# Optimization experiments

Hardware: AMD Instinct MI355X
Metric: run time of the kernel (lower is better)

Reference implementation:

```python
import jax, jax.numpy as jnp
from jax import lax

D_MODEL = 1024
BATCH = 2
SEQ = 8192
DEPTH = 2

CTX_LEN = 256
GRID_W = 64
ROPE_THETA = 10000.0
NORM_EPS = 1e-6

RET_HEADS = 4
RET_DK = 32
RET_DV = 64
RET_CHUNK = 128
RET_WIDTH = RET_HEADS * RET_DV
MLA_HEADS = 8
MLA_Q_RANK = 384
MLA_KV_RANK = 256
MLA_NOPE = 64
MLA_ROPE = 32
MLA_DV = 64
MLA_SCALE = (MLA_NOPE + MLA_ROPE) ** -0.5
ATTN_BLOCK = 128
MLA_WIDTH = MLA_HEADS * MLA_DV
POOL_WINDOWS = (2, 4, 8, 16)
POOL_GROUP = 64
POOL_WIDTH = 4 * POOL_GROUP

MIX_WIDTH = RET_WIDTH + MLA_WIDTH + POOL_WIDTH
IN_SECTIONS = (RET_HEADS * RET_DK, RET_HEADS * RET_DK, RET_WIDTH, RET_WIDTH,
               MLA_Q_RANK, MLA_KV_RANK, MLA_ROPE, POOL_WIDTH)
IN_WIDTH = 2 * RET_HEADS * RET_DK + 2 * RET_WIDTH + MLA_Q_RANK + MLA_KV_RANK + MLA_ROPE + POOL_WIDTH

D_FF = 2816
CONV_WIDTH = 3


def rms_norm(x, g):
    xf = x.astype(jnp.float32)
    y = xf * lax.rsqrt(jnp.mean(xf * xf, axis=-1, keepdims=True) + NORM_EPS)
    return (y * g.astype(jnp.float32)).astype(x.dtype)


def modulate(h, shift, scale):
    return h * (1.0 + scale) + shift


def split_in_proj(p):
    offs = []
    acc = 0
    for s in IN_SECTIONS[:-1]:
        acc += s
        offs.append(acc)
    return jnp.split(p, offs, axis=-1)


def split_heads(t, n_heads):
    B, T, _ = t.shape
    return t.reshape(B, T, n_heads, -1).transpose(0, 2, 1, 3)


def merge_heads(t):
    B, H, T, d = t.shape
    return t.transpose(0, 2, 1, 3).reshape(B, T, H * d)


def axial_rope_tables(rows, rot_dim):
    row = jnp.repeat(jnp.arange(rows, dtype=jnp.float32), GRID_W)
    col = jnp.tile(jnp.arange(GRID_W, dtype=jnp.float32), rows)
    n_freq = rot_dim // 4
    inv = ROPE_THETA ** (-jnp.arange(n_freq, dtype=jnp.float32) / n_freq)
    ang = jnp.concatenate([row[:, None] * inv, col[:, None] * inv], axis=-1)
    return jnp.cos(ang), jnp.sin(ang)


def apply_rope(x, cos, sin):
    xf = x.astype(jnp.float32)
    h = xf.shape[-1] // 2
    x1, x2 = xf[..., :h], xf[..., h:]
    return jnp.concatenate([x1 * cos - x2 * sin, x2 * cos + x1 * sin], axis=-1).astype(x.dtype)


def retention_chunkwise(q, k, v, log_g, s0, include_diag):
    B, H, T, _ = q.shape
    dv = v.shape[-1]
    n = T // RET_CHUNK
    idx = jnp.arange(RET_CHUNK, dtype=jnp.float32)
    diff = idx[:, None] - idx[None, :]
    mask = diff >= (0.0 if include_diag else 1.0)
    dmat = jnp.where(mask, jnp.exp(log_g[:, None, None] * jnp.maximum(diff, 0.0)), 0.0)
    q_dec = jnp.exp(log_g[:, None] * (idx + 1.0))[:, :, None]
    k_dec = jnp.exp(log_g[:, None] * (RET_CHUNK - 1.0 - idx))[:, :, None]
    c_dec = jnp.exp(log_g * RET_CHUNK)[:, None, None]

    def chunks(t):
        return jnp.moveaxis(t.reshape(B, H, n, RET_CHUNK, t.shape[-1]), 2, 0)

    def step(s, inp):
        qi, ki, vi = inp
        a = jnp.einsum('bhqd,bhkd->bhqk', qi, ki) * dmat
        o = jnp.einsum('bhqk,bhkv->bhqv', a, vi) + jnp.einsum('bhqd,bhdv->bhqv', qi * q_dec, s)
        s = s * c_dec + jnp.einsum('bhkd,bhkv->bhdv', ki * k_dec, vi)
        return s, o

    _, o = lax.scan(step, s0, (chunks(q), chunks(k), chunks(v)))
    return jnp.moveaxis(o, 0, 2).reshape(B, H, T, dv)


def retention_mixer(lat, ctx, decay_f, decay_b, cos, sin, with_ctx_out):
    log_gf = jax.nn.log_sigmoid(decay_f.astype(jnp.float32))
    log_gb = jax.nn.log_sigmoid(decay_b.astype(jnp.float32))

    def ret_q(q, rotate):
        q = split_heads(q, RET_HEADS).astype(jnp.float32)
        return apply_rope(q, cos, sin) if rotate else q

    def ret_kv(k, v, rotate):
        k = split_heads(k, RET_HEADS).astype(jnp.float32) * (RET_DK ** -0.5)
        if rotate:
            k = apply_rope(k, cos, sin)
        return k, split_heads(v, RET_HEADS).astype(jnp.float32)

    def bidir(q, k, v, s_f, s_b):
        fwd = retention_chunkwise(q, k, v, log_gf, s_f, True)
        bwd = retention_chunkwise(jnp.flip(q, 2), jnp.flip(k, 2), jnp.flip(v, 2), log_gb, s_b, False)
        return fwd + jnp.flip(bwd, 2)

    def finish(o, g):
        o = o * lax.rsqrt(jnp.mean(o * o, axis=-1, keepdims=True) + NORM_EPS)
        return (merge_heads(o) * jax.nn.silu(g.astype(jnp.float32))).astype(g.dtype)

    kc, vc = ret_kv(ctx[1], ctx[2], False)
    tc = kc.shape[2]
    m = jnp.arange(tc, dtype=jnp.float32)
    s_f = jnp.einsum('bhmd,bhme->bhde', kc * jnp.exp(log_gf[:, None] * (tc - 1.0 - m))[:, :, None], vc)
    s_b = jnp.einsum('bhmd,bhme->bhde', kc * jnp.exp(log_gb[:, None] * m)[:, :, None], vc)

    ql = ret_q(lat[0], True)
    kl, vl = ret_kv(lat[1], lat[2], True)
    y_lat = finish(bidir(ql, kl, vl, s_f, s_b), lat[3])
    y_ctx = None
    if with_ctx_out:
        z = jnp.zeros_like(s_f)
        y_ctx = finish(bidir(ret_q(ctx[0], False), kc, vc, z, z), ctx[3])
    return y_lat, y_ctx


def mla_attend(qn, qr, kn, kr, v):
    s = jnp.einsum('bhqd,bhkd->bhqk', qn, kn) + jnp.einsum('bhqr,bkr->bhqk', qr, kr)
    p = jax.nn.softmax(s.astype(jnp.float32) * MLA_SCALE, axis=-1)
    return jnp.einsum('bhqk,bhkd->bhqd', p.astype(v.dtype), v)


def mla_mixer(lat, ctx, q_norm_g, w_uq, kv_norm_g, w_ukv, cos, sin, with_ctx_out):

    def queries(cq, rotate):
        B, T, _ = cq.shape
        q = (rms_norm(cq, q_norm_g) @ w_uq).reshape(B, T, MLA_HEADS, MLA_NOPE + MLA_ROPE).transpose(0, 2, 1, 3)
        qn, qr = q[..., :MLA_NOPE], q[..., MLA_NOPE:]
        return qn, (apply_rope(qr, cos, sin) if rotate else qr)

    def keys_values(ckv, kr, rotate):
        B, T, _ = ckv.shape
        kv = (rms_norm(ckv, kv_norm_g) @ w_ukv).reshape(B, T, MLA_HEADS, MLA_NOPE + MLA_DV).transpose(0, 2, 1, 3)
        kr = apply_rope(kr, cos, sin) if rotate else kr
        return kv[..., :MLA_NOPE], kr, kv[..., MLA_NOPE:]

    kn_c, kr_c, v_c = keys_values(ctx[1], ctx[2], False)
    kn_l, kr_l, v_l = keys_values(lat[1], lat[2], True)
    kn = jnp.concatenate([kn_c, kn_l], axis=2)
    kr = jnp.concatenate([kr_c, kr_l], axis=1)
    v = jnp.concatenate([v_c, v_l], axis=2)

    qn, qr = queries(lat[0], True)
    B, H, T, _ = qn.shape
    nb = T // ATTN_BLOCK

    def blocks(t):
        return jnp.moveaxis(t.reshape(B, H, nb, ATTN_BLOCK, t.shape[-1]), 2, 0)

    o = lax.map(lambda qb: mla_attend(qb[0], qb[1], kn, kr, v), (blocks(qn), blocks(qr)))
    y_lat = merge_heads(jnp.moveaxis(o, 0, 2).reshape(B, H, T, MLA_DV))
    y_ctx = None
    if with_ctx_out:
        qn_c, qr_c = queries(ctx[0], False)
        y_ctx = merge_heads(mla_attend(qn_c, qr_c, kn_c, kr_c, v_c))
    return y_lat, y_ctx


def pool_mixer(x, pool_w, pool_scale):
    B, T, _ = x.shape
    xf = x.astype(jnp.float32)
    cs = jnp.pad(jnp.cumsum(xf, axis=1), ((0, 0), (1, 0), (0, 0)))
    t = jnp.arange(T)
    parts = []
    for gi, w in enumerate(POOL_WINDOWS):
        sl = slice(gi * POOL_GROUP, (gi + 1) * POOL_GROUP)
        lo = jnp.clip(t - w // 2, 0, T)
        hi = jnp.clip(t + w - w // 2, 0, T)
        csg = cs[:, :, sl]
        mean = (csg[:, hi] - csg[:, lo]) / (hi - lo).astype(jnp.float32)[None, :, None]
        parts.append(mean - xf[:, :, sl])
    d = jnp.stack(parts, axis=2)
    y = jnp.einsum('btgc,gcd->btgd', d, pool_w.astype(jnp.float32)).reshape(B, T, POOL_WIDTH)
    return (y * pool_scale.astype(jnp.float32)).astype(x.dtype)


def conv_ffn(h, w_up, conv_w, conv_b, w_down):
    u = h @ w_up
    up = jnp.pad(u, ((0, 0), (1, 1), (0, 0)))
    u = up[:, :-2] * conv_w[0] + up[:, 1:-1] * conv_w[1] + up[:, 2:] * conv_w[2] + conv_b
    a, b = jnp.split(u, 2, axis=-1)
    return (jax.nn.silu(a) * b) @ w_down


def trunk_layer(x, xc, mod, mod_c, norm1_g, w_in, ret_decay_f, ret_decay_b, mla_q_norm_g, w_uq,
                mla_kv_norm_g, w_ukv, pool_w, pool_scale, w_out, norm2_g, w_up, conv_w, conv_b, w_down,
                cos_r, sin_r, cos_m, sin_m, with_ctx_out):
    sh1, sc1, g1, sh2, sc2, g2 = jnp.split(mod, 6, axis=-1)
    sh1c, sc1c, g1c, sh2c, sc2c, g2c = jnp.split(mod_c, 6, axis=-1)
    p = split_in_proj(modulate(rms_norm(x, norm1_g), sh1, sc1) @ w_in)
    pc = split_in_proj(modulate(rms_norm(xc, norm1_g), sh1c, sc1c) @ w_in)

    y_ret, y_ret_c = retention_mixer((p[0], p[1], p[2], p[3]), (pc[0], pc[1], pc[2], pc[3]),
                                     ret_decay_f, ret_decay_b, cos_r, sin_r, with_ctx_out)
    y_mla, y_mla_c = mla_mixer((p[4], p[5], p[6]), (pc[4], pc[5], pc[6]), mla_q_norm_g, w_uq,
                               mla_kv_norm_g, w_ukv, cos_m, sin_m, with_ctx_out)
    y_pool = pool_mixer(p[7], pool_w, pool_scale)

    x = x + g1 * (jnp.concatenate([y_ret, y_mla, y_pool], axis=-1) @ w_out)
    x = x + g2 * conv_ffn(modulate(rms_norm(x, norm2_g), sh2, sc2), w_up, conv_w, conv_b, w_down)
    if with_ctx_out:
        y_pool_c = pool_mixer(pc[7], pool_w, pool_scale)
        xc = xc + g1c * (jnp.concatenate([y_ret_c, y_mla_c, y_pool_c], axis=-1) @ w_out)
        xc = xc + g2c * conv_ffn(modulate(rms_norm(xc, norm2_g), sh2c, sc2c), w_up, conv_w, conv_b, w_down)
    return x, xc


def setup_inputs(seed: int = 0) -> dict:
    key = jax.random.key(seed)
    ks = jax.random.split(key, 24)
    f32 = jnp.float32
    L = DEPTH

    def nrm(k, shape, scale):
        return jax.random.normal(k, shape, f32) * scale

    def gain(k, shape):
        return 1.0 + 0.02 * jax.random.normal(k, shape, f32)

    heads = jnp.arange(RET_HEADS, dtype=f32)
    decay_logit = jnp.log(jnp.exp2(5.0 + heads) - 1.0)
    return {
        'x': nrm(ks[0], (BATCH, SEQ, D_MODEL), 1.0),
        'c': nrm(ks[1], (BATCH, D_MODEL), 1.0),
        'ctx': nrm(ks[2], (BATCH, CTX_LEN, D_MODEL), 1.0),
        'c_ctx': nrm(ks[3], (D_MODEL,), 1.0),
        'w_mod': nrm(ks[4], (L, D_MODEL, 6 * D_MODEL), 0.5 * D_MODEL ** -0.5),
        'b_mod': nrm(ks[5], (L, 6 * D_MODEL), 0.01),
        'norm1_g': gain(ks[6], (L, D_MODEL)),
        'w_in': nrm(ks[7], (L, D_MODEL, IN_WIDTH), D_MODEL ** -0.5),
        'ret_decay_f': decay_logit + nrm(ks[8], (L, RET_HEADS), 0.1),
        'ret_decay_b': decay_logit + nrm(ks[9], (L, RET_HEADS), 0.1),
        'mla_q_norm_g': gain(ks[10], (L, MLA_Q_RANK)),
        'w_uq': nrm(ks[11], (L, MLA_Q_RANK, MLA_HEADS * (MLA_NOPE + MLA_ROPE)), MLA_Q_RANK ** -0.5),
        'mla_kv_norm_g': gain(ks[12], (L, MLA_KV_RANK)),
# ... rest of the reference not shown
```

## Files before the change

### kernel.hip

```cpp
#include <hip/hip_runtime.h>
#include <hip/hip_cooperative_groups.h>
#include <cstdio>
#include <cstdint>
namespace cg = cooperative_groups;

#ifndef MK_MULTI
#define MK_MULTI 0
#endif

namespace pg8 {
#define PG8_LAS __attribute__((address_space(3)))
typedef unsigned short bf16_t;
typedef short bf16x8 __attribute__((ext_vector_type(8)));
typedef float f32x4 __attribute__((ext_vector_type(4)));
typedef unsigned u32x4 __attribute__((ext_vector_type(4)));
constexpr int BM = 256, BK = 64, HALF = 128, HTB = HALF * BK * 2  , STAGE_BYTES = 8 * HTB, NXCD = 8, WGM = 8;

__host__ __device__ __forceinline__ int lds_byte(int r, int c) { const int st = (r >> 4) * 2 + (c >> 5), rr = r & 15, cc = c & 31, ob = rr * 64 + cc * 2; return st * 1024 + (ob ^ (((ob >> 9) & 1) << 5)); }
__host__ __device__ __forceinline__ void stage_rc(int b, int& R, int& C) { const int st = b / 1024, sb = b % 1024, swz = sb ^ (((sb >> 9) & 1) << 5); R = (st >> 1) * 16 + swz / 64; C = (st & 1) * 32 + (swz % 64) / 2; }
__host__ __device__ __forceinline__ int perm32(int rho) { const int n = rho >> 4, i = rho & 15; return 8 * (i >> 2) + 4 * n + (i & 3); }

struct Unit { int pm, pn; };
struct Gemm { const bf16_t* A; const bf16_t* Bt; int M, N, K, lda, ldb; };

// ... 293 lines not shown
    for (int j = 0; j < 4; ++j) { const int n = (lane >> 3) + 8 * j; const float* s = scr + (8 * c) * 33 + n;
        u32x4 o; o.x = pk2(s[0 * 33], s[1 * 33]); o.y = pk2(s[2 * 33], s[3 * 33]); o.z = pk2(s[4 * 33], s[5 * 33]); o.w = pk2(s[6 * 33], s[7 * 33]);
        *(u32x4*)(WT + (size_t)(n0 + n) * K + k0 + 8 * c) = o; }
    asm volatile("s_waitcnt lgkmcnt(0)" ::: "memory");
}
DEV int map_in(int n0) { return n0 < 1440 ? n0 : (n0 < INW ? -2 : -1); }
DEV int map_kn(int n0) { return (n0 >> 6) * 128 + (n0 & 63); }
DEV int map_v(int n0) { return (n0 >> 6) * 128 + 64 + (n0 & 63); }
DEV int map_up(int n0) { const int pn = n0 >> 8, w = n0 & 255; return w < 128 ? 128 * pn + w : DFF + 128 * pn + (w - 128); }

DEV void phase_prep(const Params& p, unsigned char* lds) {
    const int tid = otid(), lane = tid & 63, wid = tid >> 6;
    unsigned char* ws = p.ws;
    { f32x2* rope = (f32x2*)(ws + OFF_ROPE);
      for (int idx = blockIdx.x * NWG_T + tid; idx < TL * 16; idx += gridDim.x * NWG_T) { const int t = idx >> 4, i = idx & 15; const int pos = i < 8 ? (t >> 6) : (t & 63);
          const float inv = exp2f(-(float)(i & 7) * 0.125f * 13.287712379549449f); const float ang = (float)pos * inv; f32x2 cs; cs.x = __cosf(ang); cs.y = __sinf(ang); rope[idx] = cs; } }
    { float* scv = (float*)lds;
      float* red = scv + 3 * 1024;
      for (int i = tid; i < 3 * 1024; i += NWG_T) { const int v = i >> 10, k = i & 1023; const float cv = v < 2 ? p.c[v * 1024 + k] : p.c_ctx[k]; scv[i] = siluf(cv); }
      __syncthreads();
      float* modv = (float*)(ws + OFF_MOD);
      for (int it = blockIdx.x; it < 192; it += gridDim.x) { const int l = it / 96, col0 = (it % 96) * 64;
          const float* wm = p.w_mod + (size_t)l * 1024 * 6144 + col0 + lane; float a0 = 0.f, a1 = 0.f, a2 = 0.f;
#pragma unroll 16
          for (int k = wid * 128; k < wid * 128 + 128; ++k) { const float w = wm[(size_t)k * 6144]; a0 += scv[k] * w; a1 += scv[1024 + k] * w; a2 += scv[2048 + k] * w; }
          red[(wid * 3 + 0) * 64 + lane] = a0; red[(wid * 3 + 1) * 64 + lane] = a1; red[(wid * 3 + 2) * 64 + lane] = a2;
          __syncthreads();
          if (tid < 192) { const int v = tid >> 6, cl = tid & 63; float s = 0.f;
#pragma unroll
              for (int w = 0; w < 8; ++w) s += red[(w * 3 + v) * 64 + cl];
              modv[((size_t)l * 3 + v) * 6144 + col0 + cl] = s + p.b_mod[l * 6144 + col0 + cl]; }
          __syncthreads(); }
    }
    { float* scr = (float*)(lds + 32768 + wid * 8704);
      const int gw = blockIdx.x * 8 + wid, NGW = gridDim.x * 8;
      constexpr int I_IN = 16 * 56, I_UQ = 6 * 24, I_KN = 4 * 16, I_V = 4 * 16, I_OUT = 16 * 32, I_UP = 16 * 176, I_DN = 44 * 32, I_L = I_IN + I_UQ + I_KN + I_V + I_OUT + I_UP + I_DN;
      for (int it = gw; it < 2 * I_L; it += NGW) { const int l = it / I_L; int r = it - l * I_L; bf16_t* wl = (bf16_t*)(ws + OFF_W) + (size_t)l * W_LAYER;
          const float* src; int K, Nsrc, nbn, mp; size_t doff;
          if (r < I_IN) { src = p.w_in + (size_t)l * 1024 * INW; K = 1024; Nsrc = INW; nbn = 56; mp = 1; doff = W_IN; }
          else if ((r -= I_IN) < I_UQ) { src = p.w_uq + (size_t)l * 384 * 768; K = 384; Nsrc = 768; nbn = 24; mp = 0; doff = W_UQ; }
          else if ((r -= I_UQ) < I_KN) { src = p.w_ukv + (size_t)l * 256 * 1024; K = 256; Nsrc = 1024; nbn = 16; mp = 2; doff = W_KN; }
          else if ((r -= I_KN) < I_V) { src = p.w_ukv + (size_t)l * 256 * 1024; K = 256; Nsrc = 1024; nbn = 16; mp = 3; doff = W_V; }
          else if ((r -= I_V) < I_OUT) { src = p.w_out + (size_t)l * 1024 * 1024; K = 1024; Nsrc = 1024; nbn = 32; mp = 0; doff = W_OUT; }
          else if ((r -= I_OUT) < I_UP) { src = p.w_up + (size_t)l * 1024 * 5632; K = 1024; Nsrc = 5632; nbn = 176; mp = 4; doff = W_UP; }
          else { r -= I_UP; src = p.w_down + (size_t)l * DFF * 1024; K = DFF; Nsrc = 1024; nbn = 32; mp = 0; doff = W_DN; }
          const int kb = r / nbn, nb = r - kb * nbn, n0 = nb * 32;
          const int cs = mp == 0 ? n0 : mp == 1 ? map_in(n0) : mp == 2 ? map_kn(n0) : mp == 3 ? map_v(n0) : map_up(n0);
          if (cs != -2) transpose_item(src, K, Nsrc, wl + doff, n0, cs, kb * 64, scr, lane); }
    }
    { for (int idx = blockIdx.x * NWG_T + tid; idx < 2 * 1024 * 256; idx += gridDim.x * NWG_T) { const int n = idx & 255, k = (idx >> 8) & 1023, l = idx >> 18; const int g = n >> 6, d = n & 63;
          const float* wr = p.w_in + ((size_t)l * 1024 + k) * INW + 1440 + g * 64; const float* pw = p.pool_w + ((size_t)(l * 4 + g) * 64) * 64 + d; float s = 0.f;
#pragma unroll 8
          for (int c = 0; c < 64; ++c) s += wr[c] * pw[c * 64];
          ((bf16_t*)(ws + OFF_W) + (size_t)l * W_LAYER + W_IN)[(size_t)(1440 + n) * 1024 + k] = (bf16_t)f2bf(s * p.pool_scale[l * 256 + n]); } }
}

DEV void phase_norm(const Params& p, int l, int which, bool first, const float* pgate) {
    const int tid = otid(); const int lane = tid & 63, wid = tid >> 6; const int gw = blockIdx.x * 8 + wid, NGW = gridDim.x * 8;
    float* X = (float*)(p.ws + OFF_X); bf16_t* HN = (bf16_t*)(p.ws + OFF_HN);
    const float* modv = (const float*)(p.ws + OFF_MOD) + (size_t)l * 3 * 6144;
    const float* g = (which == 0 ? p.norm1_g : p.norm2_g) + l * 1024;
    for (int r = gw; r < R; r += NGW) {
        const int b = r / RB, s = r - b * RB; const int mi = s < NCTX ? 2 : b;
        const float* src = first ? (s < NCTX ? p.ctx + ((size_t)b * NCTX + s) * 1024 : p.x + ((size_t)b * TL + (s - NCTX)) * 1024) : X + (size_t)r * 1024;
        const f32x4* xr = (const f32x4*)src + lane; f32x4 v[4]; float ss = 0.f;
#pragma unroll
// ... 28 lines not shown
        for (int j = 0; j < 4; ++j) { const f32x4 gg = ((const f32x4*)p.final_norm_g)[lane + 64 * j]; o[64 * j] = v[j] * rs * gg; } }
}

DEV void phase_rowwise(const Params& p, int l) {
    const int tid = otid(); const int lane = tid & 63, wid = tid >> 6; const int gw = blockIdx.x * 8 + wid, NGW = gridDim.x * 8;
    bf16_t* P = (bf16_t*)p.out; const f32x2* rope = (const f32x2*)(p.ws + OFF_ROPE);
    const float* qg = p.mla_q_norm_g + l * 384; const float* kg = p.mla_kv_norm_g + l * 256;
    for (int r = gw; r < R; r += NGW) {
        bf16_t* pr = P + (size_t)r * INW; const int b = r / RB, s = r - b * RB;
        { unsigned* q2 = (unsigned*)(pr + 768) + lane; unsigned w[3]; float ss = 0.f;
#pragma unroll
          for (int j = 0; j < 3; ++j) { w[j] = q2[64 * j]; const float a = bf2f(w[j] & 0xffff), c2 = bf2f(w[j] >> 16); ss += a * a + c2 * c2; }
          const float rs = rsqrtf(wave_sum(ss) * (1.f / 384.f) + EPS);
#pragma unroll
          for (int j = 0; j < 3; ++j) { const int c0 = 2 * (lane + 64 * j); q2[64 * j] = pk2(bf2f(w[j] & 0xffff) * rs * qg[c0], bf2f(w[j] >> 16) * rs * qg[c0 + 1]); } }
        { u32x2* k4 = (u32x2*)(pr + 1152) + lane; const u32x2 w = *k4;
          const float a0 = bf2f(w.x & 0xffff), a1 = bf2f(w.x >> 16), a2 = bf2f(w.y & 0xffff), a3 = bf2f(w.y >> 16);
          const float rs = rsqrtf(wave_sum((a0 * a0 + a1 * a1) + (a2 * a2 + a3 * a3)) * (1.f / 256.f) + EPS);
          const f32x4 gg = ((const f32x4*)kg)[lane]; u32x2 o; o.x = pk2(a0 * rs * gg.x, a1 * rs * gg.y); o.y = pk2(a2 * rs * gg.z, a3 * rs * gg.w); *k4 = o; }
        if (s >= NCTX && lane < 16) { const f32x2 cs = rope[(s - NCTX) * 16 + lane];
          const float x1 = bf2f(pr[1408 + lane]), x2 = bf2f(pr[1408 + 16 + lane]);
          pr[1408 + lane] = (bf16_t)f2bf(x1 * cs.x - x2 * cs.y); pr[1408 + 16 + lane] = (bf16_t)f2bf(x2 * cs.x + x1 * cs.y); }
    }
}

DEV void phase_pool(const Params& p) {
    const int tid = otid(); const bf16_t* P = (const bf16_t*)p.out; bf16_t* MIX = (bf16_t*)(p.ws + OFF_HN);
    for (int idx = blockIdx.x * NWG_T + tid; idx < R * 32; idx += gridDim.x * NWG_T) { const int r = idx >> 5, cg = idx & 31; const int half = 1 << (cg >> 3);
        const int b = r / RB, s = r - b * RB; const int seq0 = s < NCTX ? b * RB : b * RB + NCTX; const int T = s < NCTX ? NCTX : TL; const int t = r - seq0;
        const int lo = max(t - half, 0), hi = min(t + half, T); float sum[8];
#pragma unroll
        for (int j = 0; j < 8; ++j) sum[j] = 0.f;
        const bf16_t* base = P + (size_t)seq0 * INW + 1440 + cg * 8;
        for (int tt = lo; tt < hi; ++tt) { const bf16x8 v = *(const bf16x8*)(base + (size_t)tt * INW);
#pragma unroll
            for (int j = 0; j < 8; ++j) sum[j] += bf2f((unsigned short)v[j]); }
        const bf16x8 me = *(const bf16x8*)(base + (size_t)t * INW); const float ic = 1.0f / (float)(hi - lo); float o[8];
#pragma unroll
        for (int j = 0; j < 8; ++j) o[j] = sum[j] * ic - bf2f((unsigned short)me[j]);
        *(bf16x8*)(MIX + (size_t)r * 1024 + 768 + cg * 8) = pack8(o[0], o[1], o[2], o[3], o[4], o[5], o[6], o[7]); }
}

DEV float log2_sigmoid(float d) { return -log1pf(__expf(-d)) * 1.4426950408889634f; }
DEV void states_item(const Params& p, int l, unsigned char* lds, int it) {
    const int tid = otid(); const bf16_t* P = (const bf16_t*)p.out; const f32x2* rope = (const f32x2*)(p.ws + OFF_ROPE);
    float* SLOC = (float*)(p.ws + OFF_OV + OV_SLOC);
    const int gc = it >> 2, h = it & 3;
    bf16_t* kk = (bf16_t*)lds;
    bf16_t* vv = kk + 128 * 32;
    float* dec = (float*)(vv + 128 * 64);
    const int cb = gc % 66; const bool lat = cb >= 2; const int t0 = (cb - 2) * 128; const int r0 = gc * 128;
    if (tid < 256) { const int dir = tid >> 7, idx = tid & 127;
        const float lg = log2_sigmoid((dir == 0 ? p.ret_decay_f : p.ret_decay_b)[l * 4 + h]); dec[tid] = exp2f(lg * (dir == 0 ? (float)(127 - idx) : (float)idx)); }
    else { const int task = tid - 256; const int tok = task >> 1, c = task & 1;
        const bf16_t* src = P + (size_t)(r0 + tok) * INW + 128 + h * 32 + 8 * c; const bf16x8 lo = *(const bf16x8*)src, hi = *(const bf16x8*)(src + 16);
        float o1[8], o2[8];
#pragma unroll
        for (int j = 0; j < 8; ++j) { float x1 = bf2f((unsigned short)lo[j]), x2 = bf2f((unsigned short)hi[j]);
            if (lat) { const f32x2 cs = rope[(t0 + tok) * 16 + 8 * c + j]; const float y1 = x1 * cs.x - x2 * cs.y, y2 = x2 * cs.x + x1 * cs.y; x1 = y1; x2 = y2; }
            o1[j] = x1 * 0.17677669529663687f; o2[j] = x2 * 0.17677669529663687f; }
        bf16_t* dst = kk + tok * 32 + 8 * c;
        *(bf16x8*)dst = pack8(o1[0], o1[1], o1[2], o1[3], o1[4], o1[5], o1[6], o1[7]); *(bf16x8*)(dst + 16) = pack8(o2[0], o2[1], o2[2], o2[3], o2[4], o2[5], o2[6], o2[7]); }
    for (int task = tid; task < 1024; task += NWG_T) { const int tok = task >> 3, ch = task & 7; *(u32x4*)(vv + tok * 64 + ch * 8) = *(const u32x4*)(P + (size_t)(r0 + tok) * INW + 256 + h * 64 + ch * 8); }
    __syncthreads();
    { const int d = tid >> 4, dvg = tid & 15; float af[4], ab[4];
#pragma unroll
      for (int j = 0; j < 4; ++j) { af[j] = 0.f; ab[j] = 0.f; }
#pragma unroll 4
      for (int i = 0; i < 128; ++i) { const float kv = bf2f(kk[i * 32 + d]); const float kf = kv * dec[i], kb = kv * dec[128 + i];
// ... 23 lines not shown
    m0 = __builtin_fmaxf(__builtin_fmaxf(m0, s0[7]), s0[8]); m1 = __builtin_fmaxf(__builtin_fmaxf(m1, s1[7]), s1[8]);
    m0 = __builtin_fmaxf(__builtin_fmaxf(m0, s0[9]), s0[10]); m1 = __builtin_fmaxf(__builtin_fmaxf(m1, s1[9]), s1[10]);
    m0 = __builtin_fmaxf(__builtin_fmaxf(m0, s0[11]), s0[12]); m1 = __builtin_fmaxf(__builtin_fmaxf(m1, s1[11]), s1[12]);
    m0 = __builtin_fmaxf(__builtin_fmaxf(m0, s0[13]), s0[14]); m1 = __builtin_fmaxf(__builtin_fmaxf(m1, s1[13]), s1[14]);
    return __builtin_fmaxf(__builtin_fmaxf(m0, s0[15]), __builtin_fmaxf(m1, s1[15]));
}
DEV void attn_unit(const Params& p, unsigned char* lds, int u) {
    const int tid = otid(), lane = tid & 63, wid = tid >> 6, l32 = lane & 31, hi = lane >> 5;
    const bf16_t* Q = (const bf16_t*)(p.ws + OFF_OV + OV_Q); const bf16_t* KN = (const bf16_t*)(p.ws + OFF_OV + OV_KN); const bf16_t* VT = (const bf16_t*)(p.ws + OFF_OV + OV_VT);
    const bf16_t* P = (const bf16_t*)p.out; bf16_t* MIX = (bf16_t*)(p.ws + OFF_HN); const f32x2* rope = (const f32x2*)(p.ws + OFF_ROPE);
    const bool isctx = u >= 512; int b, h, qrow0, NT;
    if (!isctx) { b = u >> 8; h = (u >> 5) & 7; qrow0 = b * RB + NCTX + (u & 31) * 256; NT = 132; } else { const int v = u - 512; b = v >> 3; h = v & 7; qrow0 = b * RB; NT = 4; }
    const int krow0 = b * RB; const int qrow = qrow0 + wid * 32 + l32;
    bf16x8 qf[6];
    { const bf16_t* qp = Q + (size_t)qrow * 768 + h * 96 + hi * 8;
#pragma unroll
      for (int d0 = 0; d0 < 6; ++d0) qf[d0] = *(const bf16x8*)(qp + d0 * 16);
      if (!isctx) { const f32x2* rp = rope + (size_t)(qrow - (b * RB + NCTX)) * 16 + hi * 8;
#pragma unroll
          for (int j = 0; j < 8; ++j) { const f32x2 cs = rp[j]; const float x1 = bf2f((unsigned short)qf[4][j]), x2 = bf2f((unsigned short)qf[5][j]);
              qf[4][j] = (short)f2bf(x1 * cs.x - x2 * cs.y); qf[5][j] = (short)f2bf(x2 * cs.x + x1 * cs.y); } } }
    const bf16_t* sp[3]; int sstep[3], lo[3];
#pragma unroll
    for (int k = 0; k < 2; ++k) { const int c = tid + k * 512; const int key = c / 12, part = c - key * 12; lo[k] = key * AT_KP + part * 16;
        if (part < 8) { sp[k] = KN + (size_t)(krow0 + key) * 512 + h * 64 + part * 8; sstep[k] = 64 * 512; } else { sp[k] = P + (size_t)(krow0 + key) * INW + 1408 + (part - 8) * 8; sstep[k] = 64 * INW; } }
    { const int dv = tid >> 3, kc = tid & 7; lo[2] = dv * AT_VP + kc * 16; sp[2] = VT + (size_t)(h * 64 + dv) * R + krow0 + kc * 8; sstep[2] = 64; }
    const bool hasK2 = tid < 256;
    u32x4 st[3];
#define AT_GLOADK() do { st[0] = *(const u32x4*)sp[0]; sp[0] += sstep[0]; if (hasK2) { st[1] = *(const u32x4*)sp[1]; sp[1] += sstep[1]; } } while (0)
#define AT_GLOADV() do { st[2] = *(const u32x4*)sp[2]; sp[2] += sstep[2]; } while (0)
#define AT_LSTOREK(buf) do { *(u32x4*)((buf) + lo[0]) = st[0]; if (hasK2) *(u32x4*)((buf) + lo[1]) = st[1]; } while (0)
#define AT_LSTOREV(buf) do { unsigned char* d_ = (buf) + lo[2]; *(u32x2*)d_ = (u32x2){st[2].x, st[2].y}; *(u32x2*)(d_ + 8) = (u32x2){st[2].z, st[2].w}; } while (0)
#define AT_SB() __builtin_amdgcn_sched_barrier(0)
    f32x16 o0, o1, sa0, sa1, sb0, sb1;
#pragma unroll
    for (int r = 0; r < 16; ++r) { o0[r] = 0.f; o1[r] = 0.f; sa0[r] = 0.f; sa1[r] = 0.f; }
    float mrun = 0.f, lsum = 0.f;
    __syncthreads();
    AT_GLOADK(); AT_GLOADV(); AT_LSTOREK(lds); AT_LSTOREV(lds + AT_V0);
    AT_GLOADK(); AT_LSTOREK(lds + AT_KB);
    __syncthreads();
    { const unsigned char* ka = lds + l32 * AT_KP + hi * 16;
#pragma unroll
      for (int d0 = 0; d0 < 6; ++d0) { const bf16x8 a0 = *(const bf16x8*)(ka + d0 * 32), a1 = *(const bf16x8*)(ka + 32 * AT_KP + d0 * 32);
          sa0 = __builtin_amdgcn_mfma_f32_32x32x16_bf16(a0, qf[d0], sa0, 0, 0, 0); sa1 = __builtin_amdgcn_mfma_f32_32x32x16_bf16(a1, qf[d0], sa1, 0, 0, 0); } }
#define AT_STEP(SA0, SA1, SB0, SB1, tt) do { \
        const int t_ = (tt); const bool nxt_ = t_ + 1 < NT; \
        const unsigned char* kb_ = lds + ((t_ + 1) & 1) * AT_KB; const unsigned char* vb_ = lds + AT_V0 + (t_ & 1) * AT_VBS; \
        if (t_ + 2 < NT) AT_GLOADK(); \
        if (nxt_) AT_GLOADV(); \
        bf16x8 kfr[12]; u32x2 vfr[16]; \
        { const unsigned char* ka = kb_ + l32 * AT_KP + hi * 16; \
          _Pragma("unroll") for (int d0 = 0; d0 < 6; ++d0) { kfr[2 * d0] = *(const bf16x8*)(ka + d0 * 32); kfr[2 * d0 + 1] = *(const bf16x8*)(ka + 32 * AT_KP + d0 * 32); } } \
        { const float mx = at_max32(SA0, SA1); \
          if (t_ == 0 || __any(mx > 8.0f)) { \
              const float rm = fmaxf(mx, __shfl_xor(mx, 32)); const float delta = (t_ == 0) ? rm : fmaxf(rm, 0.f); const float alpha = (t_ == 0) ? 1.0f : __builtin_amdgcn_exp2f(-delta); \
              mrun += delta; \
              _Pragma("unroll") for (int r = 0; r < 16; ++r) { SA0[r] -= delta; SA1[r] -= delta; o0[r] *= alpha; o1[r] *= alpha; } \
              lsum *= alpha; } } \
        { const float nm = -mrun; _Pragma("unroll") for (int r = 0; r < 16; ++r) { SB0[r] = nm; SB1[r] = nm; } } \
        float ls0 = 0.f, ls1 = 0.f; \
        AT_SB(); \
        _Pragma("unroll") for (int i = 0; i < 8; ++i) { \
            if (i & 1) SB1 = __builtin_amdgcn_mfma_f32_32x32x16_bf16(kfr[i], qf[i >> 1], SB1, 0, 0, 0); else SB0 = __builtin_amdgcn_mfma_f32_32x32x16_bf16(kfr[i], qf[i >> 1], SB0, 0, 0, 0); \
            SA0[2 * i] = __builtin_amdgcn_exp2f(SA0[2 * i]); SA0[2 * i + 1] = __builtin_amdgcn_exp2f(SA0[2 * i + 1]); SA1[2 * i] = __builtin_amdgcn_exp2f(SA1[2 * i]); SA1[2 * i + 1] = __builtin_amdgcn_exp2f(SA1[2 * i + 1]); \
            ls0 += SA0[2 * i] + SA0[2 * i + 1]; ls1 += SA1[2 * i] + SA1[2 * i + 1]; \
            AT_SB(); } \
        { const unsigned char* va = vb_ + l32 * AT_VP + hi * 8; \
          _Pragma("unroll") for (int kj = 0; kj < 4; ++kj) { const unsigned char* vp = va + kj * 32; \
              vfr[4 * kj + 0] = *(const u32x2*)vp; vfr[4 * kj + 1] = *(const u32x2*)(vp + 16); vfr[4 * kj + 2] = *(const u32x2*)(vp + 32 * AT_VP); vfr[4 * kj + 3] = *(const u32x2*)(vp + 32 * AT_VP + 16); } } \
        bf16x8 pb[4]; \
        _Pragma("unroll") for (int i = 8; i < 12; ++i) { const int kj = i - 8; const int jp = kj & 1; \
            if (i & 1) SB1 = __builtin_amdgcn_mfma_f32_32x32x16_bf16(kfr[i], qf[i >> 1], SB1, 0, 0, 0); else SB0 = __builtin_amdgcn_mfma_f32_32x32x16_bf16(kfr[i], qf[i >> 1], SB0, 0, 0, 0); \
            if (kj < 2) pb[kj] = pack8(SA0[8 * jp + 0], SA0[8 * jp + 1], SA0[8 * jp + 2], SA0[8 * jp + 3], SA0[8 * jp + 4], SA0[8 * jp + 5], SA0[8 * jp + 6], SA0[8 * jp + 7]); \
            else        pb[kj] = pack8(SA1[8 * jp + 0], SA1[8 * jp + 1], SA1[8 * jp + 2], SA1[8 * jp + 3], SA1[8 * jp + 4], SA1[8 * jp + 5], SA1[8 * jp + 6], SA1[8 * jp + 7]); \
            AT_SB(); } \
        lsum += ls0 + ls1; \
        _Pragma("unroll") for (int kj = 0; kj < 4; ++kj) { \
            const bf16x8 A0 = __builtin_bit_cast(bf16x8, (u32x4){vfr[4 * kj].x, vfr[4 * kj].y, vfr[4 * kj + 1].x, vfr[4 * kj + 1].y}); \
            const bf16x8 A1 = __builtin_bit_cast(bf16x8, (u32x4){vfr[4 * kj + 2].x, vfr[4 * kj + 2].y, vfr[4 * kj + 3].x, vfr[4 * kj + 3].y}); \
            o0 = __builtin_amdgcn_mfma_f32_32x32x16_bf16(A0, pb[kj], o0, 0, 0, 0); o1 = __builtin_amdgcn_mfma_f32_32x32x16_bf16(A1, pb[kj], o1, 0, 0, 0); } \
        if (t_ + 2 < NT) AT_LSTOREK(lds + (t_ & 1) * AT_KB); \
        if (nxt_) AT_LSTOREV(lds + AT_V0 + ((t_ + 1) & 1) * AT_VBS); \
        __syncthreads(); \
    } while (0)
    for (int t = 0; t < NT; t += 2) { AT_STEP(sa0, sa1, sb0, sb1, t); AT_STEP(sb0, sb1, sa0, sa1, t + 1); }
    lsum += __shfl_xor(lsum, 32);
    const float inv = 1.0f / lsum;
    bf16_t* op = MIX + (size_t)qrow * 1024 + 256 + h * 64 + 4 * hi;
#pragma unroll
    for (int g4 = 0; g4 < 4; ++g4) { u32x2 w0, w1; w0.x = pk2(o0[4 * g4] * inv, o0[4 * g4 + 1] * inv); w0.y = pk2(o0[4 * g4 + 2] * inv, o0[4 * g4 + 3] * inv);
        w1.x = pk2(o1[4 * g4] * inv, o1[4 * g4 + 1] * inv); w1.y = pk2(o1[4 * g4 + 2] * inv, o1[4 * g4 + 3] * inv);
        *(u32x2*)(op + 8 * g4) = w0; *(u32x2*)(op + 32 + 8 * g4) = w1; }
#undef AT_GLOADK
#undef AT_GLOADV
#undef AT_LSTOREK
#undef AT_LSTOREV
#undef AT_STEP
#undef AT_SB
}

constexpr int RT_VP = 264, RT_SP = 144, RT_VB = 2 * 64 * RT_VP;
DEV void retout_unit(const Params& p, int l, unsigned char* lds, int u) {
    const int tid = otid(), lane = tid & 63, wid = tid >> 6, l32 = lane & 31, hi = lane >> 5;
    const int gc = u >> 1, hp = u & 1; const int cb = gc % 66; const bool lat = cb >= 2; const int t0 = (cb - 2) * 128; const int r0 = gc * 128;
    const bf16_t* P = (const bf16_t*)p.out; bf16_t* MIX = (bf16_t*)(p.ws + OFF_HN); const f32x2* rope = (const f32x2*)(p.ws + OFF_ROPE);
    const float* SIN = (const float*)(p.ws + OFF_OV + OV_SIN);
    bf16_t* VTl = (bf16_t*)lds; bf16_t* STl = (bf16_t*)(lds + RT_VB);
    __syncthreads();
    for (int task = tid; task < 2048; task += NWG_T) { const int hh = task >> 10, key = (task >> 3) & 127, ch = task & 7;
        const bf16x8 v = *(const bf16x8*)(P + (size_t)(r0 + key) * INW + 256 + (2 * hp + hh) * 64 + ch * 8);
#pragma unroll
        for (int j = 0; j < 8; ++j) VTl[(hh * 64 + ch * 8 + j) * (RT_VP / 2) + key] = (bf16_t)v[j]; }
    for (int task = tid; task < 8192; task += NWG_T) { const int dv = task & 63, k = (task >> 6) & 31, dir = (task >> 11) & 1, hh = task >> 12;
        STl[(hh * 64 + dv) * (RT_SP / 2) + dir * 32 + k] = (bf16_t)f2bf(SIN[((size_t)(gc * 4 + 2 * hp + hh) * 2 + dir) * 2048 + k * 64 + dv]); }
    __syncthreads();
    const int hh = wid >> 2, h = 2 * hp + hh, qblk = wid & 3; const int n = 32 * qblk + l32; const int rq = r0 + n;
    const float lf = log2_sigmoid(p.ret_decay_f[l * 4 + h]), lb = log2_sigmoid(p.ret_decay_b[l * 4 + h]);
// ... 139 lines not shown
            XB_SPIN(xb_ld(&bar[XB_XGEN(b.x)]) == gen, bar);
            __builtin_amdgcn_fence(__ATOMIC_ACQUIRE, "agent");
            asm volatile("s_waitcnt vmcnt(0)" ::: "memory");
        }
    }
    __syncthreads();
}


constexpr size_t OFF_CTL = 250000128; constexpr int CTL_BYTES = 16384;
#if defined(__HIP_DEVICE_COMPILE__)
#define KP() const __attribute__((address_space(4))) Params* kp_ = (const __attribute__((address_space(4))) Params*)__builtin_amdgcn_kernarg_segment_ptr(); asm volatile("" : "+s"(kp_)); const Params p = *kp_; \
    bf16_t* HN = (bf16_t*)(p.ws + OFF_HN); bf16_t* P = (bf16_t*)p.out; float* X = (float*)(p.ws + OFF_X); (void)HN; (void)P; (void)X
#else
#define KP() const Params p = p_arg; bf16_t* HN = (bf16_t*)(p.ws + OFF_HN); bf16_t* P = (bf16_t*)p.out; float* X = (float*)(p.ws + OFF_X); (void)HN; (void)P; (void)X
#endif
#define WL() const bf16_t* wl = (const bf16_t*)(p.ws + OFF_W) + (size_t)l * W_LAYER; const float* modv = (const float*)(p.ws + OFF_MOD) + (size_t)l * 3 * 6144; (void)wl; (void)modv
#ifndef DUPM
#define DUPM 0
#endif
#define REP(bit) for (int rep_ = 0; rep_ < (((DUPM) >> (bit)) & 1) + 1; ++rep_)
constexpr int PH_PER_LAYER = 10, N_PHASES = 2 + 2 * PH_PER_LAYER;
__global__ void __launch_bounds__(512, 2) mk_fwd(Params p_arg) {
    extern __shared__ __attribute__((aligned(16))) unsigned char lds[];
    cg::grid_group grid = cg::this_grid();
    const int G = gridDim.x, bx = blockIdx.x; const int vcu = (G % 8 == 0) ? (bx % 8) * (G / 8) + bx / 8 : bx;
    LAS unsigned char* ldsl = (LAS unsigned char*)lds;
    const int ph_lo = p_arg.ph_lo, ph_hi = p_arg.ph_hi;
    volatile LAS unsigned* misc = (volatile LAS unsigned*)(ldsl + (LDS_BYTES - 64));
    { const int t0_ = otid(); if (t0_ < 16) misc[t0_] = 0u; }
    __syncthreads();
    if (ph_hi - ph_lo > 1) (void)xcd_barrier_post((unsigned*)(p_arg.ws + OFF_CTL), misc);
    for (int ph = ph_lo; ph < ph_hi; ++ph) {
        if (ph == 0) { KP(); REP(9) { phase_prep(p, lds); __syncthreads(); } }
        else if (ph == N_PHASES - 1) { KP(); phase_final(p);
#if (DUPM >> 10) & 1
            for (int i = 0; i < 20; ++i) grid.sync();
#endif
        }
        else {
            const int l = (ph - 1) / PH_PER_LAYER, sp = (ph - 1) % PH_PER_LAYER;
            if (sp == 0) { KP(); phase_norm(p, l, 0, l == 0, l == 1 ? (const float*)(p.ws + OFF_MOD) + 2 * 6144 + 5120 : nullptr); }
            else if (sp == 1) { KP(); WL(); REP(1) { __syncthreads();
                pg8::Gemm g{HN, wl + W_IN, R, 1792, 1024, 1024, 1024}; pg8::StaticOrder S; S.init(R, 1792, G, bx);
                pg8::EpiStore E{P, INW, INW, 1.0f};
                pg8::gemm_phase<pg8::EpiStore, pg8::StaticOrder, true, true>(ldsl, g, S, E); } }
            else if (sp == 2) { KP(); phase_rowwise(p, l); __syncthreads();
                REP(2) phase_pool(p);
                REP(3) for (int it = bx; it < 528; it += G) states_item(p, l, lds, it); }
            else if (sp == 3) { KP(); WL(); REP(4) { __syncthreads();
                { pg8::Gemm g{P + 768, wl + W_UQ, R, 768, 384, INW, 384}; pg8::StaticOrder S; S.init(R, 768, G, bx);
                  pg8::EpiStore E{(bf16_t*)(p.ws + OFF_OV + OV_Q), 768, 768, 0.14724444f};
                  pg8::gemm_phase<pg8::EpiStore, pg8::StaticOrder, true, true>(ldsl, g, S, E); }
                __syncthreads();
                { pg8::Gemm g{P + 1152, wl + W_KN, R, 512, 256, INW, 256}; pg8::StaticOrder S; S.init(R, 512, G, (bx + 58) % G);
                  pg8::EpiStore E{(bf16_t*)(p.ws + OFF_OV + OV_KN), 512, 512, 1.0f};
                  pg8::gemm_phase<pg8::EpiStore, pg8::StaticOrder, true, true>(ldsl, g, S, E); }
                __syncthreads();
                { pg8::Gemm g{wl + W_V, P + 1152, 512, R, 256, 256, INW}; pg8::StaticOrder S; S.init(512, R, G, (bx + 182) % G);
                  pg8::EpiStore E{(bf16_t*)(p.ws + OFF_OV + OV_VT), R, R, 1.0f};
                  pg8::gemm_phase<pg8::EpiStore, pg8::StaticOrder, true, true>(ldsl, g, S, E); }
                if (bx >= G - 64) scan_threads(p, l, (bx - (G - 64)) * NWG_T + otid()); } }
            else if (sp == 4) { KP();
                REP(5) for (int u = vcu; u < (l == 0 ? 528 : 512); u += G) attn_unit(p, lds, u);
                REP(6) for (int u = G - 1 - bx; u < (l == 0 ? 264 : 256); u += G) retout_unit(p, l, lds, l == 0 ? u : u + 4 * (u >> 7) + 4); }
            else if (sp == 5) { KP(); WL(); __syncthreads();
                { pg8::Gemm g{HN, wl + W_OUT, R, 1024, 1024, 1024, 1024}; pg8::StaticOrder S; S.init(16384, 1024, G, bx, 1);
                  pg8::EpiResid E{X, modv + 2048, 0};
                  pg8::gemm_phase<pg8::EpiResid, pg8::StaticOrder, true, true>(ldsl, g, S, E); }
                if (l == 0 && bx < 32) { __syncthreads(); const int q = bx >> 3;
                  pg8::Gemm g{HN + q * 256, wl + W_OUT + q * 256, 512, 1024, 256, 1024, 1024}; pg8::StaticOrder S; S.init(512, 1024, G, bx & 7, 2);
                  pg8::EpiPart E{(float*)(p.ws + OFF_PART) + (size_t)q * 524288, 0};
                  pg8::gemm_phase<pg8::EpiPart, pg8::StaticOrder, true, true>(ldsl, g, S, E); } }
            else if (sp == 6) { KP(); WL(); phase_norm(p, l, 1, false, l == 0 ? modv + 2 * 6144 + 2048 : nullptr); }
            else if (sp == 7) { KP(); WL(); REP(7) { __syncthreads();
// ... 49 lines not shown
```

Before: 2.402 ms.

## Split weight prep from mod prep, unroll pooling window, overlap attention max with PV MFMAs

Weight transposition is split out of phase_prep into a separate phase_prep_weights, now run at the start of layer 0's norm phase so it shares that phase with the norm work. The multi-scale pooling loop becomes a fixed 16-wide masked window load, letting the loads issue together instead of in a variable-length loop. In attention, the next tile's row max is computed while the PV MFMAs run, and the -mrun bias is supplied as the initial MFMA accumulator. These changes add extra masked loads in pooling and more live registers in attention.

```diff
diff --git a/kernel.hip b/kernel.hip
--- a/kernel.hip
+++ b/kernel.hip
@@ -349,6 +349,10 @@
               modv[((size_t)l * 3 + v) * 6144 + col0 + cl] = s + p.b_mod[l * 6144 + col0 + cl]; }
           __syncthreads(); }
     }
+}
+DEV void phase_prep_weights(const Params& p, unsigned char* lds) {
+    const int tid = otid(), lane = tid & 63, wid = tid >> 6;
+    unsigned char* ws = p.ws;
     { float* scr = (float*)(lds + 32768 + wid * 8704);
       const int gw = blockIdx.x * 8 + wid, NGW = gridDim.x * 8;
       constexpr int I_IN = 16 * 56, I_UQ = 6 * 24, I_KN = 4 * 16, I_V = 4 * 16, I_OUT = 16 * 32, I_UP = 16 * 176, I_DN = 44 * 32, I_L = I_IN + I_UQ + I_KN + I_V + I_OUT + I_UP + I_DN;
@@ -443,9 +447,13 @@
 #pragma unroll
         for (int j = 0; j < 8; ++j) sum[j] = 0.f;
         const bf16_t* base = P + (size_t)seq0 * INW + 1440 + cg * 8;
-        for (int tt = lo; tt < hi; ++tt) { const bf16x8 v = *(const bf16x8*)(base + (size_t)tt * INW);
-#pragma unroll
-            for (int j = 0; j < 8; ++j) sum[j] += bf2f((unsigned short)v[j]); }
+        { bf16x8 wv[16]; const bf16x8 zz = {0, 0, 0, 0, 0, 0, 0, 0};
+#pragma unroll
+          for (int k = 0; k < 16; ++k) { const int tt = t - 8 + k; wv[k] = (tt >= lo && tt < hi) ? *(const bf16x8*)(base + (size_t)tt * INW) : zz; }
+#pragma unroll
+          for (int k = 0; k < 16; ++k)
+#pragma unroll
+              for (int j = 0; j < 8; ++j) sum[j] += bf2f((unsigned short)wv[k][j]); }
         const bf16x8 me = *(const bf16x8*)(base + (size_t)t * INW); const float ic = 1.0f / (float)(hi - lo); float o[8];
 #pragma unroll
         for (int j = 0; j < 8; ++j) o[j] = sum[j] * ic - bf2f((unsigned short)me[j]);
@@ -535,9 +543,9 @@
 #define AT_LSTOREK(buf) do { *(u32x4*)((buf) + lo[0]) = st[0]; if (hasK2) *(u32x4*)((buf) + lo[1]) = st[1]; } while (0)
 #define AT_LSTOREV(buf) do { unsigned char* d_ = (buf) + lo[2]; *(u32x2*)d_ = (u32x2){st[2].x, st[2].y}; *(u32x2*)(d_ + 8) = (u32x2){st[2].z, st[2].w}; } while (0)
 #define AT_SB() __builtin_amdgcn_sched_barrier(0)
-    f32x16 o0, o1, sa0, sa1, sb0, sb1;
-#pragma unroll
-    for (int r = 0; r < 16; ++r) { o0[r] = 0.f; o1[r] = 0.f; sa0[r] = 0.f; sa1[r] = 0.f; }
+    f32x16 o0, o1, sa0, sa1, sb0, sb1, negm;
+#pragma unroll
+    for (int r = 0; r < 16; ++r) { o0[r] = 0.f; o1[r] = 0.f; sa0[r] = 0.f; sa1[r] = 0.f; negm[r] = 0.f; }
     float mrun = 0.f, lsum = 0.f;
     __syncthreads();
     AT_GLOADK(); AT_GLOADV(); AT_LSTOREK(lds); AT_LSTOREV(lds + AT_V0);
@@ -555,17 +563,17 @@
         bf16x8 kfr[12]; u32x2 vfr[16]; \
         { const unsigned char* ka = kb_ + l32 * AT_KP + hi * 16; \
           _Pragma("unroll") for (int d0 = 0; d0 < 6; ++d0) { kfr[2 * d0] = *(const bf16x8*)(ka + d0 * 32); kfr[2 * d0 + 1] = *(const bf16x8*)(ka + 32 * AT_KP + d0 * 32); } } \
-        { const float mx = at_max32(SA0, SA1); \
+        { const float mx = mxc; \
           if (t_ == 0 || __any(mx > 8.0f)) { \
               const float rm = fmaxf(mx, __shfl_xor(mx, 32)); const float delta = (t_ == 0) ? rm : fmaxf(rm, 0.f); const float alpha = (t_ == 0) ? 1.0f : __builtin_amdgcn_exp2f(-delta); \
               mrun += delta; \
               _Pragma("unroll") for (int r = 0; r < 16; ++r) { SA0[r] -= delta; SA1[r] -= delta; o0[r] *= alpha; o1[r] *= alpha; } \
-              lsum *= alpha; } } \
-        { const float nm = -mrun; _Pragma("unroll") for (int r = 0; r < 16; ++r) { SB0[r] = nm; SB1[r] = nm; } } \
+              lsum *= alpha; { const float nm = -mrun; _Pragma("unroll") for (int r = 0; r < 16; ++r) negm[r] = nm; } } } \
         float ls0 = 0.f, ls1 = 0.f; \
         AT_SB(); \
         _Pragma("unroll") for (int i = 0; i < 8; ++i) { \
-            if (i & 1) SB1 = __builtin_amdgcn_mfma_f32_32x32x16_bf16(kfr[i], qf[i >> 1], SB1, 0, 0, 0); else SB0 = __builtin_amdgcn_mfma_f32_32x32x16_bf16(kfr[i], qf[i >> 1], SB0, 0, 0, 0); \
+            if (i == 0) SB0 = __builtin_amdgcn_mfma_f32_32x32x16_bf16(kfr[0], qf[0], negm, 0, 0, 0); else if (i == 1) SB1 = __builtin_amdgcn_mfma_f32_32x32x16_bf16(kfr[1], qf[0], negm, 0, 0, 0); \
+            else if (i & 1) SB1 = __builtin_amdgcn_mfma_f32_32x32x16_bf16(kfr[i], qf[i >> 1], SB1, 0, 0, 0); else SB0 = __builtin_amdgcn_mfma_f32_32x32x16_bf16(kfr[i], qf[i >> 1], SB0, 0, 0, 0); \
             SA0[2 * i] = __builtin_amdgcn_exp2f(SA0[2 * i]); SA0[2 * i + 1] = __builtin_amdgcn_exp2f(SA0[2 * i + 1]); SA1[2 * i] = __builtin_amdgcn_exp2f(SA1[2 * i]); SA1[2 * i + 1] = __builtin_amdgcn_exp2f(SA1[2 * i + 1]); \
             ls0 += SA0[2 * i] + SA0[2 * i + 1]; ls1 += SA1[2 * i] + SA1[2 * i + 1]; \
             AT_SB(); } \
@@ -579,14 +587,20 @@
             else        pb[kj] = pack8(SA1[8 * jp + 0], SA1[8 * jp + 1], SA1[8 * jp + 2], SA1[8 * jp + 3], SA1[8 * jp + 4], SA1[8 * jp + 5], SA1[8 * jp + 6], SA1[8 * jp + 7]); \
             AT_SB(); } \
         lsum += ls0 + ls1; \
+        float mq0 = SB0[0], mq1 = SB1[0]; \
         _Pragma("unroll") for (int kj = 0; kj < 4; ++kj) { \
             const bf16x8 A0 = __builtin_bit_cast(bf16x8, (u32x4){vfr[4 * kj].x, vfr[4 * kj].y, vfr[4 * kj + 1].x, vfr[4 * kj + 1].y}); \
             const bf16x8 A1 = __builtin_bit_cast(bf16x8, (u32x4){vfr[4 * kj + 2].x, vfr[4 * kj + 2].y, vfr[4 * kj + 3].x, vfr[4 * kj + 3].y}); \
-            o0 = __builtin_amdgcn_mfma_f32_32x32x16_bf16(A0, pb[kj], o0, 0, 0, 0); o1 = __builtin_amdgcn_mfma_f32_32x32x16_bf16(A1, pb[kj], o1, 0, 0, 0); } \
+            o0 = __builtin_amdgcn_mfma_f32_32x32x16_bf16(A0, pb[kj], o0, 0, 0, 0); o1 = __builtin_amdgcn_mfma_f32_32x32x16_bf16(A1, pb[kj], o1, 0, 0, 0); \
+            mq0 = __builtin_fmaxf(__builtin_fmaxf(mq0, SB0[4 * kj]), SB0[4 * kj + 1]); mq1 = __builtin_fmaxf(__builtin_fmaxf(mq1, SB1[4 * kj]), SB1[4 * kj + 1]); \
+            mq0 = __builtin_fmaxf(__builtin_fmaxf(mq0, SB0[4 * kj + 2]), SB0[4 * kj + 3]); mq1 = __builtin_fmaxf(__builtin_fmaxf(mq1, SB1[4 * kj + 2]), SB1[4 * kj + 3]); \
+            AT_SB(); } \
+        mxc = __builtin_fmaxf(mq0, mq1);            \
         if (t_ + 2 < NT) AT_LSTOREK(lds + (t_ & 1) * AT_KB); \
         if (nxt_) AT_LSTOREV(lds + AT_V0 + ((t_ + 1) & 1) * AT_VBS); \
         __syncthreads(); \
     } while (0)
+    float mxc = at_max32(sa0, sa1);
     for (int t = 0; t < NT; t += 2) { AT_STEP(sa0, sa1, sb0, sb1, t); AT_STEP(sb0, sb1, sa0, sa1, t + 1); }
     lsum += __shfl_xor(lsum, 32);
     const float inv = 1.0f / lsum;
@@ -792,7 +806,7 @@
     __syncthreads();
     if (ph_hi - ph_lo > 1) (void)xcd_barrier_post((unsigned*)(p_arg.ws + OFF_CTL), misc);
     for (int ph = ph_lo; ph < ph_hi; ++ph) {
-        if (ph == 0) { KP(); REP(9) { phase_prep(p, lds); __syncthreads(); } }
+        if (ph == 0) { KP(); phase_prep(p, lds); __syncthreads(); }
         else if (ph == N_PHASES - 1) { KP(); phase_final(p);
 #if (DUPM >> 10) & 1
             for (int i = 0; i < 20; ++i) grid.sync();
@@ -800,7 +814,8 @@
         }
         else {
             const int l = (ph - 1) / PH_PER_LAYER, sp = (ph - 1) % PH_PER_LAYER;
-            if (sp == 0) { KP(); phase_norm(p, l, 0, l == 0, l == 1 ? (const float*)(p.ws + OFF_MOD) + 2 * 6144 + 5120 : nullptr); }
+            if (sp == 0) { KP(); if (l == 0) REP(9) { phase_prep_weights(p, lds); __syncthreads(); }
+                phase_norm(p, l, 0, l == 0, l == 1 ? (const float*)(p.ws + OFF_MOD) + 2 * 6144 + 5120 : nullptr); }
             else if (sp == 1) { KP(); WL(); REP(1) { __syncthreads();
                 pg8::Gemm g{HN, wl + W_IN, R, 1792, 1024, 1024, 1024}; pg8::StaticOrder S; S.init(R, 1792, G, bx);
                 pg8::EpiStore E{P, INW, INW, 1.0f};
```

Result: faster. 2.337 ms (-2.7%).
